# Optimization experiments

Hardware: AMD Instinct MI355X
Metric: run time of the kernel (lower is better)

## Reference

```python
import math
import jax, jax.numpy as jnp
from jax import lax
import numpy as np

D_MODEL = 1024
BATCH = 8
SEQ = 2048
DEPTH = 2
DEC_BATCH = 128
DEC_SEQ = 8
PAST_LEN = 16384

MIX_W = D_MODEL // 2
N_BRANCH = 4
RET_HEADS = 4
RET_DK = MIX_W // RET_HEADS
RET_DV = MIX_W // RET_HEADS
RET_CHUNK = 64
ROPE_BASE = 10000.0
SSD_HEADDIM = 64
SSD_HEADS = MIX_W // SSD_HEADDIM
SSD_GROUPS = 2
SSD_HPG = SSD_HEADS // SSD_GROUPS
SSD_STATE = 128
SSD_CONV = 4
SSD_CHUNK = 64
SSD_CONV_DIM = MIX_W + 2 * SSD_GROUPS * SSD_STATE
HG_HEADS = 4
HG_DK = MIX_W // HG_HEADS
HG_DV = MIX_W // HG_HEADS
HG_CHUNK = 64
S5_GROUP = 16
S5_GROUPS = MIX_W // S5_GROUP
S5_STATE = 64
D_FF = 4 * D_MODEL
GATE_COLS = N_BRANCH * D_MODEL
IN_COLS = 4 * MIX_W + (MIX_W + SSD_CONV_DIM + SSD_HEADS) + 4 * MIX_W + MIX_W + GATE_COLS
EPS = 1e-6


def _rmsnorm(x, g):
    xf = x.astype(jnp.float32)
    y = xf * lax.rsqrt(jnp.mean(xf * xf, axis=-1, keepdims=True) + EPS)
    return (y * g.astype(jnp.float32)).astype(x.dtype)


def _head_groupnorm(o, g):
    mu = jnp.mean(o, axis=-1, keepdims=True)
    var = jnp.mean(jnp.square(o - mu), axis=-1, keepdims=True)
    return (o - mu) * lax.rsqrt(var + EPS) * g.astype(jnp.float32)


def _chunk_len(L, c):
    return c if L % c == 0 else L


def _to_chunks(a, c):
    B, L = a.shape[:2]
    return jnp.moveaxis(a.reshape((B, L // c, c) + a.shape[2:]), 1, 0)


def _from_chunks(a):
    a = jnp.moveaxis(a, 0, 1)
    return a.reshape((a.shape[0], a.shape[1] * a.shape[2]) + a.shape[3:])


def _masked_exp(mask, seg):
    return jnp.where(mask, jnp.exp(jnp.where(mask, seg, 0.0)), 0.0)


def _rope(x, pos):
    half = x.shape[-1] // 2
    inv = ROPE_BASE ** (-jnp.arange(half, dtype=jnp.float32) / half)
    ang = pos.astype(jnp.float32)[:, None] * inv[None, :]
    cos = jnp.cos(ang)[None, :, None, :]
    sin = jnp.sin(ang)[None, :, None, :]
    x1, x2 = x[..., :half], x[..., half:]
    return jnp.concatenate([x1 * cos - x2 * sin, x1 * sin + x2 * cos], axis=-1)


def _retention(q, k, v, pos, s0):
    L = q.shape[1]
    c = _chunk_len(L, RET_CHUNK)
    q = _rope(q, pos)
    k = _rope(k, pos) * (RET_DK ** -0.5)
    log_g = jnp.log(1.0 - 2.0 ** (-5.0 - jnp.arange(RET_HEADS, dtype=jnp.float32)))
    idx = jnp.arange(c, dtype=jnp.float32)
    diff = idx[:, None] - idx[None, :]
    dmat = jnp.where(diff >= 0, jnp.exp(log_g[:, None, None] * jnp.maximum(diff, 0.0)), 0.0)
    q_dec = jnp.exp(log_g[None, :] * (idx[:, None] + 1.0))
    k_dec = jnp.exp(log_g[None, :] * (c - 1.0 - idx[:, None]))
    chunk_dec = jnp.exp(log_g * c)

    def step(S, blk):
        qc, kc, vc = blk
        att = jnp.einsum('bihd,bjhd->bhij', qc, kc) * dmat
        o = jnp.einsum('bhij,bjhe->bihe', att, vc)
        o = o + jnp.einsum('bihd,bhde->bihe', qc * q_dec[None, :, :, None], S)
        S = S * chunk_dec[None, :, None, None] + jnp.einsum('bjhd,bjhe->bhde', kc * k_dec[None, :, :, None], vc)
        return S, o

    S, o = lax.scan(step, s0, (_to_chunks(q, c), _to_chunks(k, c), _to_chunks(v, c)))
    return _from_chunks(o), S


def _causal_conv(xbc, buf, w, b):
    L = xbc.shape[1]
    full = jnp.concatenate([buf, xbc], axis=1)
    w = w.astype(jnp.float32)
    out = b.astype(jnp.float32) + full[:, 0:L] * w[0]
    for j in range(1, SSD_CONV):
        out = out + full[:, j:j + L] * w[j]
    return jax.nn.silu(out), full[:, -(SSD_CONV - 1):]


def _ssd(x, dt_raw, bm, cm, s0, a_log, dt_bias, d_skip):
    L = x.shape[1]
    c = _chunk_len(L, SSD_CHUNK)
    A = -jnp.exp(a_log.astype(jnp.float32))
    dt = jax.nn.softplus(dt_raw + dt_bias.astype(jnp.float32))
    dA = dt * A
    xdt = x * dt[..., None]
    mask = jnp.tril(jnp.ones((c, c), dtype=bool))

    def step(S, blk):
        xdtc, dAc, bc, cc = blk
        cum = jnp.cumsum(dAc, axis=1)
        cum_t = jnp.moveaxis(cum, 1, -1)
        seg = cum_t[..., :, None] - cum_t[..., None, :]
        lmat = _masked_exp(mask, seg)
        cb = jnp.einsum('bign,bjgn->bgij', cc, bc)
        y = jnp.einsum('bgrij,bjgrp->bigrp', cb[:, :, None] * lmat, xdtc)
        y = y + jnp.einsum('bign,bgrpn->bigrp', cc, S) * jnp.exp(cum)[..., None]
        decay_end = jnp.exp(cum[:, -1:] - cum)
        S = S * jnp.exp(cum[:, -1])[..., None, None] + jnp.einsum('bjgn,bjgrp->bgrpn', bc, xdtc * decay_end[..., None])
        return S, y

    S, y = lax.scan(step, s0, tuple(_to_chunks(a, c) for a in (xdt, dA, bm, cm)))
    y = _from_chunks(y) + x * d_skip.astype(jnp.float32)[..., None]
    return y, S


def _hgrn2(q, f_logit, i, lb, s0):
    L = q.shape[1]
    c = _chunk_len(L, HG_CHUNK)
    q = jax.nn.silu(q)
    f = lb + (1.0 - lb) * jax.nn.sigmoid(f_logit)
    log_f = jnp.log(f)
    k = (1.0 - lb) * jax.nn.sigmoid(-f_logit)
    mask = jnp.tril(jnp.ones((c, c), dtype=bool))[:, :, None, None]

    def step(S, blk):
        qc, kc, ic, lfc = blk
        G = jnp.cumsum(lfc, axis=1)
        seg = G[:, :, None] - G[:, None, :]
        dec = _masked_exp(mask, seg)
        att = jnp.einsum('bijhd,bjhd->bhij', qc[:, :, None] * dec, kc)
        o = jnp.einsum('bhij,bjhe->bihe', att, ic)
        o = o + jnp.einsum('bihd,bhde->bihe', qc * jnp.exp(G), S)
        g_last = G[:, -1]
        S = S * jnp.exp(g_last)[..., None] + jnp.einsum('bjhd,bjhe->bhde', kc * jnp.exp(g_last[:, None] - G), ic)
        return S, o

    S, o = lax.scan(step, s0, tuple(_to_chunks(a, c) for a in (q, k, i, log_f)))
    return _from_chunks(o), S


def _cmul(ar, ai, br, bi):
    return ar * br - ai * bi, ar * bi + ai * br


def _s5_combine(e1, e2):
    a1r, a1i, b1r, b1i = e1
    a2r, a2i, b2r, b2i = e2
    ar, ai = _cmul(a2r, a2i, a1r, a1i)
    br, bi = _cmul(a2r, a2i, b1r, b1i)
    return ar, ai, br + b2r, bi + b2i


def _s5(u, h0_re, h0_im, a_re, a_im, b_re, b_im, c_re, c_im, d, log_dt, w_glu):
    B, L = u.shape[:2]
    a_re, a_im, b_re, b_im, c_re, c_im, d, log_dt = (t.astype(jnp.float32) for t in (a_re, a_im, b_re, b_im, c_re, c_im, d, log_dt))
    dt = jnp.exp(log_dt)[:, None]
    mag = jnp.exp(dt * a_re)
    ab_re, ab_im = mag * jnp.cos(dt * a_im), mag * jnp.sin(dt * a_im)
    den = a_re * a_re + a_im * a_im
    n_re, n_im = ab_re - 1.0, ab_im
    f_re = (n_re * a_re + n_im * a_im) / den
    f_im = (n_im * a_re - n_re * a_im) / den
    bb_re = f_re[..., None] * b_re - f_im[..., None] * b_im
    bb_im = f_re[..., None] * b_im + f_im[..., None] * b_re
    bu_re = jnp.einsum('blgm,gpm->blgp', u, bb_re)
    bu_im = jnp.einsum('blgm,gpm->blgp', u, bb_im)
    i_re, i_im = _cmul(ab_re, ab_im, h0_re, h0_im)
    bu_re = bu_re.at[:, 0].add(i_re)
    bu_im = bu_im.at[:, 0].add(i_im)
    a_re_t = jnp.broadcast_to(ab_re, bu_re.shape)
    a_im_t = jnp.broadcast_to(ab_im, bu_im.shape)
    _, _, h_re, h_im = lax.associative_scan(_s5_combine, (a_re_t, a_im_t, bu_re, bu_im), axis=1)
    y = jnp.einsum('gmp,blgp->blgm', c_re, h_re) - jnp.einsum('gmp,blgp->blgm', c_im, h_im) + d * u
    z = jax.nn.gelu(y.reshape(B, L, MIX_W))
    out = z * jax.nn.sigmoid(jnp.matmul(z, w_glu.astype(jnp.float32)))
    return out, h_re[:, -1], h_im[:, -1]


def _layer(x, st, p, lb, pos):
    B, L, _ = x.shape
    h = _rmsnorm(x, p['g_pre_mix'])
    proj = jnp.matmul(h, p['w_in']).astype(jnp.float32)
    sizes = (MIX_W,) * 4 + (MIX_W, SSD_CONV_DIM, SSD_HEADS) + (MIX_W,) * 4 + (MIX_W, GATE_COLS)
    (rq, rk, rv, rg, sz, sxbc, sdt, hq, hf, hi, hg, su, gl) = jnp.split(proj, np.cumsum(sizes)[:-1].tolist(), axis=-1)

    def heads(a, n):
        return a.reshape(B, L, n, a.shape[-1] // n)

    o_ret, s_ret = _retention(heads(rq, RET_HEADS), heads(rk, RET_HEADS), heads(rv, RET_HEADS), pos, st['ret'])
    o_ret = _head_groupnorm(o_ret, p['ret_gn']).reshape(B, L, MIX_W) * jax.nn.silu(rg)

    xbc, conv_new = _causal_conv(sxbc, st['conv'], p['ssd_conv_w'], p['ssd_conv_b'])
    xs, bm, cm = jnp.split(xbc, [MIX_W, MIX_W + SSD_GROUPS * SSD_STATE], axis=-1)
    grp = (SSD_GROUPS, SSD_HPG)
    y, s_ssd = _ssd(xs.reshape(B, L, SSD_GROUPS, SSD_HPG, SSD_HEADDIM), sdt.reshape(B, L, SSD_GROUPS, SSD_HPG),
                    bm.reshape(B, L, SSD_GROUPS, SSD_STATE), cm.reshape(B, L, SSD_GROUPS, SSD_STATE),
                    st['ssd'].reshape(B, SSD_GROUPS, SSD_HPG, SSD_HEADDIM, SSD_STATE),
                    p['ssd_a_log'].reshape(grp), p['ssd_dt_bias'].reshape(grp), p['ssd_d'].reshape(grp))
    y = y.reshape(B, L, MIX_W) * jax.nn.silu(sz)
    o_ssd = _rmsnorm(y.reshape(B, L, SSD_GROUPS, MIX_W // SSD_GROUPS), p['ssd_norm'].reshape(SSD_GROUPS, MIX_W // SSD_GROUPS)).reshape(B, L, MIX_W)
    s_ssd = s_ssd.reshape(B, SSD_HEADS, SSD_HEADDIM, SSD_STATE)

    o_hg, s_hg = _hgrn2(heads(hq, HG_HEADS), heads(hf, HG_HEADS), heads(hi, HG_HEADS), lb.reshape(HG_HEADS, HG_DK), st['hgrn'])
    o_hg = _rmsnorm(o_hg, p['hg_norm']).reshape(B, L, MIX_W) * jax.nn.sigmoid(hg)

# ... rest of the reference not shown
```

## Files before the change

kernel.hip:

```cpp
#include <hip/hip_runtime.h>
#include <hip/hip_cooperative_groups.h>
#include <cstdio>
#include <cstdint>
namespace cg = cooperative_groups;

#ifndef SINGLE_LAUNCH
#define SINGLE_LAUNCH 1
#endif
#ifndef ONLY
#define ONLY -1
#endif
#define EN(k) (ONLY < 0 || ONLY == (k))

typedef unsigned short u16;
using bf16x8 = __attribute__((ext_vector_type(8))) short;
using bf16x4 = __attribute__((ext_vector_type(4))) short;
using f32x4  = __attribute__((ext_vector_type(4))) float;
typedef unsigned u32x4 __attribute__((ext_vector_type(4)));
#define DI __device__ __forceinline__
#define MFMA16(a, b, c) __builtin_amdgcn_mfma_f32_16x16x32_bf16((a), (b), (c), 0, 0, 0)

constexpr int MTOK = 17408;
constexpr int MPR  = 16384;
constexpr int DM   = 1024;
// ... 94 lines not shown
__device__ void phase_convert(const Params& p, char* smem) {
  constexpr int PER = 5472;
  for (int t = blockIdx.x; t < 2 * PER; t += gridDim.x) {
    int l = t / PER, r = t % PER;
    if (r < 2592) {
      int nt = r / 16, kt = r % 16;
      transpose_tile(p.in[12] + (size_t)l * DM * INC, INC, p.wt_in + (size_t)l * NIN * WLD1, WLD1, kt * 64, nt * 64, 1, smem);
    } else if (r < 3616) {
      r -= 2592; int nt = r / 16, kt = r % 16;
      transpose_tile(p.in[33] + (size_t)l * DM * DFF, DFF, p.wt_ff1 + (size_t)l * DFF * WLD1, WLD1, kt * 64, nt * 64, 0, smem);
    } else if (r < 4640) {
      r -= 3616; int nt = r / 64, kt = r % 64;
      transpose_tile(p.in[34] + (size_t)l * DFF * DM, DM, p.wt_ff2 + (size_t)l * DM * WLD4, WLD4, kt * 64, nt * 64, 0, smem);
    } else if (r < 4896) {
      r -= 4640; int nt = r / 16, kt = r % 16;
      transpose_tile(p.in[32] + (size_t)l * DM * DM, DM, p.wt_out + (size_t)l * DM * WLD1, WLD1, kt * 64, nt * 64, 0, smem);
    } else if (r < 5408) {
      r -= 4896; int b = r / 128; r %= 128; int nt = r / 8, kt = r % 8;
      transpose_tile(p.in[31] + (size_t)(l * 4 + b) * 512 * DM, DM, p.wt_br + (size_t)(l * 4 + b) * DM * WLD5, WLD5, kt * 64, nt * 64, 0, smem);
    } else {
      r -= 5408; int nt = r / 8, kt = r % 8;
      transpose_tile(p.in[30] + (size_t)l * 512 * 512, 512, p.wt_glu + (size_t)l * 512 * WLD5, WLD5, kt * 64, nt * 64, 0, smem);
    }
  }
}

__device__ void phase_rownorm(const Params& p, bool from_input, const float* __restrict__ t, const float* __restrict__ gpost,
                              const float* __restrict__ gpre, u16* __restrict__ hout) {
  const int lane = tidq() & 63, w = tidq() >> 6;
  float* xbuf = p.out;
  for (int row = blockIdx.x * 4 + w; row < MTOK; row += gridDim.x * 4) {
    const float* xin = from_input ? (row < MPR ? p.in[0] + (size_t)row * DM : p.in[1] + (size_t)(row - MPR) * DM)
                                  : xbuf + (size_t)row * DM;
    float4 x[4];
#pragma unroll
    for (int k = 0; k < 4; ++k) x[k] = *(const float4*)(xin + lane * 4 + 256 * k);
    if (t) {
      float4 tv[4];
      float ss = 0.f;
#pragma unroll
      for (int k = 0; k < 4; ++k) {
        tv[k] = *(const float4*)(t + (size_t)row * DM + lane * 4 + 256 * k);
        ss += tv[k].x * tv[k].x + tv[k].y * tv[k].y + tv[k].z * tv[k].z + tv[k].w * tv[k].w;
      }
      ss = wave_sum(ss);
      float r = rsqrtf(ss * (1.f / DM) + EPS);
#pragma unroll
      for (int k = 0; k < 4; ++k) {
        float4 g = *(const float4*)(gpost + lane * 4 + 256 * k);
        x[k].x += tv[k].x * r * g.x; x[k].y += tv[k].y * r * g.y; x[k].z += tv[k].z * r * g.z; x[k].w += tv[k].w * r * g.w;
      }
    }
#pragma unroll
    for (int k = 0; k < 4; ++k) *(float4*)(xbuf + (size_t)row * DM + lane * 4 + 256 * k) = x[k];
    if (hout) {
      float ss = 0.f;
#pragma unroll
      for (int k = 0; k < 4; ++k) ss += x[k].x * x[k].x + x[k].y * x[k].y + x[k].z * x[k].z + x[k].w * x[k].w;
      ss = wave_sum(ss);
      float r = rsqrtf(ss * (1.f / DM) + EPS);
#pragma unroll
      for (int k = 0; k < 4; ++k) {
        float4 g = *(const float4*)(gpre + lane * 4 + 256 * k);
        uint2 o;
        o.x = pack2(x[k].x * r * g.x, x[k].y * r * g.y);
        o.y = pack2(x[k].z * r * g.z, x[k].w * r * g.w);
        *(uint2*)(hout + (size_t)row * HLD + lane * 4 + 256 * k) = o;
      }
    }
  }
}

DI int swz(int r, int c) { return r * 128 + ((c ^ ((r >> 1) & 7)) << 4); }

#define GEMM_COMPUTE(AS_) do { const char* as_ = (AS_); const char* bs_ = as_ + 16384; \
  _Pragma("unroll") for (int s_ = 0; s_ < 2; ++s_) { \
    bf16x8 af_[4], bfr_[4]; \
    _Pragma("unroll") for (int i_ = 0; i_ < 4; ++i_) af_[i_] = *(const bf16x8*)(as_ + swz(wm * 64 + i_ * 16 + r16, s_ * 4 + quad)); \
    _Pragma("unroll") for (int j_ = 0; j_ < 4; ++j_) bfr_[j_] = *(const bf16x8*)(bs_ + swz(wn * 64 + j_ * 16 + r16, s_ * 4 + quad)); \
    _Pragma("unroll") for (int i_ = 0; i_ < 4; ++i_) \
      _Pragma("unroll") for (int j_ = 0; j_ < 4; ++j_) acc[i_][j_] = MFMA16(bfr_[j_], af_[i_], acc[i_][j_]); \
  } } while (0)

struct Stage { u32x4 a0, a1, a2, a3, b0, b1, b2, b3; };
DI void gload(Stage& s, const u16* ag, const u16* bg, int lda, int ldb, int kt) {
  s.a0 = *(const u32x4*)(ag + (size_t)0 * 32 * lda + kt * 64);
  s.a1 = *(const u32x4*)(ag + (size_t)1 * 32 * lda + kt * 64);
  s.a2 = *(const u32x4*)(ag + (size_t)2 * 32 * lda + kt * 64);
  s.a3 = *(const u32x4*)(ag + (size_t)3 * 32 * lda + kt * 64);
  s.b0 = *(const u32x4*)(bg + (size_t)0 * 32 * ldb + kt * 64);
  s.b1 = *(const u32x4*)(bg + (size_t)1 * 32 * ldb + kt * 64);
  s.b2 = *(const u32x4*)(bg + (size_t)2 * 32 * ldb + kt * 64);
  s.b3 = *(const u32x4*)(bg + (size_t)3 * 32 * ldb + kt * 64);
}
DI void lwrite(const Stage& s, char* d, int lr, int lc) {
  *(u32x4*)(d + swz(lr, lc)) = s.a0;
  *(u32x4*)(d + swz(lr + 32, lc)) = s.a1;
  *(u32x4*)(d + swz(lr + 64, lc)) = s.a2;
  *(u32x4*)(d + swz(lr + 96, lc)) = s.a3;
  *(u32x4*)(d + 16384 + swz(lr, lc)) = s.b0;
  *(u32x4*)(d + 16384 + swz(lr + 32, lc)) = s.b1;
  *(u32x4*)(d + 16384 + swz(lr + 64, lc)) = s.b2;
  *(u32x4*)(d + 16384 + swz(lr + 96, lc)) = s.b3;
}

template <bool DEEP>
DI void gemm_kloop(f32x4 (&acc)[4][4], const u16* __restrict__ A, int lda, const u16* __restrict__ Bt, int ldb,
                   int K, int m0, int n0, char* smem) {
  const int tid = tidq(), lane = tid & 63, w = tid >> 6, wm = w >> 1, wn = w & 1, r16 = lane & 15, quad = lane >> 4;
  const int lr = tid >> 3, lc = tid & 7;
  const u16* ag = A + (size_t)(m0 + lr) * lda + lc * 8;
  const u16* bg = Bt + (size_t)(n0 + lr) * ldb + lc * 8;
  const int nk = K >> 6;
  Stage s0;
  gload(s0, ag, bg, lda, ldb, 0);
  if (DEEP) {
    Stage s1;
    gload(s1, ag, bg, lda, ldb, 1);
    lwrite(s0, smem, lr, lc);
    __syncthreads();
    for (int kt = 0; kt < nk; kt += 2) {
      if (kt + 2 < nk) gload(s0, ag, bg, lda, ldb, kt + 2);
      GEMM_COMPUTE(smem);
      lwrite(s1, smem + 32768, lr, lc);
      __syncthreads();
      if (kt + 3 < nk) gload(s1, ag, bg, lda, ldb, kt + 3);
      GEMM_COMPUTE(smem + 32768);
      if (kt + 2 < nk) lwrite(s0, smem, lr, lc);
      __syncthreads();
    }
  } else {
    lwrite(s0, smem, lr, lc);
    __syncthreads();
    for (int kt = 0; kt < nk; ++kt) {
      const bool more = (kt + 1 < nk);
      if (more) gload(s0, ag, bg, lda, ldb, kt + 1);
      GEMM_COMPUTE(smem + (kt & 1) * 32768);
      if (more) lwrite(s0, smem + ((kt + 1) & 1) * 32768, lr, lc);
      __syncthreads();
    }
  }
}

DI void zero_acc(f32x4 (&acc)[4][4]) {
#pragma unroll
  for (int i = 0; i < 4; ++i)
#pragma unroll
    for (int j = 0; j < 4; ++j) acc[i][j] = f32x4{0.f, 0.f, 0.f, 0.f};
}

enum { EPI_BF16 = 0, EPI_SIG = 1, EPI_RELU2 = 2, EPI_F32 = 3, EPI_GLU = 4 };

template <int EPI>
DI void gemm_tile(const u16* A, int lda, const u16* Bt, int ldb, int K, int m0, int n0,
                  void* outp, int ldc, const u16* aux, int ldaux, char* smem) {
  f32x4 acc[4][4];
  zero_acc(acc);
  gemm_kloop<true>(acc, A, lda, Bt, ldb, K, m0, n0, smem);
#ifdef VAR_NOSTORE
  if (*(volatile int*)(smem + 65536 + 8) == 1 && acc[0][0][0] != 12345.678f) return;
#endif
  const int lane = tidq() & 63, w = tidq() >> 6, wm = w >> 1, wn = w & 1, r16 = lane & 15, quad = lane >> 4;
#pragma unroll
  for (int i = 0; i < 4; ++i) {
    const int m = m0 + wm * 64 + i * 16 + r16;
#pragma unroll
    for (int j = 0; j < 4; ++j) {
      const int n = n0 + wn * 64 + j * 16 + quad * 4;
      f32x4 v = acc[i][j];
      if (EPI == EPI_F32) {
        *(float4*)((float*)outp + (size_t)m * ldc + n) = make_float4(v[0], v[1], v[2], v[3]);
      } else {
        if (EPI == EPI_SIG) {
#pragma unroll
          for (int x = 0; x < 4; ++x) v[x] = sigmoidf_(v[x]);
        } else if (EPI == EPI_RELU2) {
#pragma unroll
          for (int x = 0; x < 4; ++x) { float r = fmaxf(v[x], 0.f); v[x] = r * r; }
        } else if (EPI == EPI_GLU) {
          uint2 zz = *(const uint2*)(aux + (size_t)m * ldaux + n);
          v[0] = bf2f((u16)(zz.x & 0xffff)) * sigmoidf_(v[0]);
          v[1] = bf2f((u16)(zz.x >> 16)) * sigmoidf_(v[1]);
          v[2] = bf2f((u16)(zz.y & 0xffff)) * sigmoidf_(v[2]);
          v[3] = bf2f((u16)(zz.y >> 16)) * sigmoidf_(v[3]);
        }
        uint2 o; o.x = pack2(v[0], v[1]); o.y = pack2(v[2], v[3]);
        *(uint2*)((u16*)outp + (size_t)m * ldc + n) = o;
      }
    }
  }
}

DI void merge_tile(const Params& p, int l, int m0, int n0, char* smem) {
  f32x4 macc[4][4];
  zero_acc(macc);
  const int lane = tidq() & 63, w = tidq() >> 6, wm = w >> 1, wn = w & 1, r16 = lane & 15, quad = lane >> 4;
  const u16* gates = p.pbuf;
  for (int b = 0; b < 4; ++b) {
    f32x4 acc[4][4];
    zero_acc(acc);
    gemm_kloop<false>(acc, p.obuf + b * 512, OLD, p.wt_br + (size_t)(l * 4 + b) * DM * WLD5, WLD5, 512, m0, n0, smem);
#pragma unroll
    for (int i = 0; i < 4; ++i) {
      const int m = m0 + wm * 64 + i * 16 + r16;
#pragma unroll
      for (int j = 0; j < 4; ++j) {
        const int n = n0 + wn * 64 + j * 16 + quad * 4;
        uint2 gg = *(const uint2*)(gates + (size_t)m * 4096 + b * 1024 + n);
        macc[i][j][0] += bf2f((u16)(gg.x & 0xffff)) * acc[i][j][0];
        macc[i][j][1] += bf2f((u16)(gg.x >> 16)) * acc[i][j][1];
        macc[i][j][2] += bf2f((u16)(gg.y & 0xffff)) * acc[i][j][2];
        macc[i][j][3] += bf2f((u16)(gg.y >> 16)) * acc[i][j][3];
      }
    }
  }
#pragma unroll
  for (int i = 0; i < 4; ++i) {
    const int m = m0 + wm * 64 + i * 16 + r16;
#pragma unroll
    for (int j = 0; j < 4; ++j) {
      const int n = n0 + wn * 64 + j * 16 + quad * 4;
      uint2 o; o.x = pack2(macc[i][j][0], macc[i][j][1]); o.y = pack2(macc[i][j][2], macc[i][j][3]);
      *(uint2*)(p.hb + (size_t)m * HLD + n) = o;
    }
  }
}

constexpr int QS = 136;
constexpr int TS = 20;
constexpr int OFS = 260;

template <int MODE>
__device__ void run_chain(const Params& p, int l, int seq, int sub, int seg, int pass, char* smem) {
  constexpr int NE = 2;
  const int tid = tidq(), lane = tid & 63, w = tid >> 6, r16 = lane & 15, quad = lane >> 4;
  const bool prompt = seq < 8;
  const int bidx = prompt ? seq : seq - 8;
  const int NB = prompt ? 8 : 128;
  const int L = prompt ? 2048 : 8;
  const int row0 = prompt ? seq * 2048 : MPR + (seq - 8) * 8;
  const int pos0 = prompt ? 0 : 16384;
  const int cps = p.cps;
  const int ch_begin = prompt ? seg * cps : 0;
  const int ch_end = prompt ? ch_begin + cps : 1;
  const bool light = prompt && (pass == 1);
  const bool last_seg = !prompt || (seg == p.nseg - 1);
  const int cid = seq * 12 + MODE * 4 + sub;

  u16* Qa = (u16*)smem;
  u16* Ka = (u16*)(smem + 4352);
  u16* KuT = (u16*)(smem + 8704);
  u16* VaT = (u16*)(smem + 13824);
  u16* VuT = (MODE == 1) ? (u16*)(smem + 24064) : VaT;
  float* Of = (float*)(smem + 34304);
  u16* Raw = (u16*)(smem + 34304);
  u16* Xc = (u16*)(smem + 50944);
  float* tot = (float*)(smem + 55040);
  float* cdec = (float*)(smem + 59136);
  float* dtl = (float*)(smem + 59392);
  float* rsc = (float*)(smem + 59648);
  float* clast = (float*)(smem + 60160);
  float* segacc = (float*)(smem + 60176);

  const float* sin_ = nullptr;
  float* sout = nullptr;
  if (MODE == 0) {
    if (!prompt) sin_ = p.in[2] + (((size_t)l * 128 + bidx) * 4 + sub) * 16384;
    sout = p.out + (prompt ? p.o_ret_p : p.o_ret_s) + (((size_t)l * NB + bidx) * 4 + sub) * 16384;
  } else if (MODE == 2) {
    if (!prompt) sin_ = p.in[5] + (((size_t)l * 128 + bidx) * 4 + sub) * 16384;
    sout = p.out + (prompt ? p.o_hg_p : p.o_hg_s) + (((size_t)l * NB + bidx) * 4 + sub) * 16384;
  } else {
    if (!prompt) sin_ = p.in[3] + (((size_t)l * 128 + bidx) * 8 + sub * 2 + (w >> 1)) * 8192;
    sout = p.out + (prompt ? p.o_ssd_p : p.o_ssd_s) + (((size_t)l * NB + bidx) * 8 + sub * 2 + (w >> 1)) * 8192;
  }

  float lg = 0.f;
  if (MODE == 0) lg = log1pf(-exp2f(-5.f - (float)sub));

  int sbase = (MODE == 1) ? (((w & 1) * 32 + r16) * 128 + quad * 4) : (quad * 512 + w * 32 + r16);
  asm volatile("" : "+v"(sbase));
  f32x4 S[8][NE];
#pragma unroll
  for (int t = 0; t < 8; ++t)
#pragma unroll
    for (int u = 0; u < NE; ++u) {
      if (sin_) {
        if (MODE == 1) {
          S[t][u] = *(const f32x4*)(sin_ + sbase + u * 2048 + t * 16);
        } else {
#pragma unroll
          for (int jj = 0; jj < 4; ++jj) S[t][u][jj] = sin_[sbase + t * 2048 + jj * 128 + u * 16];
        }
      } else {
        S[t][u] = f32x4{0.f, 0.f, 0.f, 0.f};
      }
    }
  if (prompt && pass == 2) {
    for (int r = 0; r < seg; ++r) {
      const uint2* sl = (const uint2*)(p.slocal + (size_t)(cid * (p.nseg - 1) + r) * 16384) + tid;
      const float* sd = p.segdec + (size_t)(cid * 7 + r) * 128;
      float dsc = 1.f;
      if (MODE == 0) dsc = __expf(lg * (float)(16 * cps));
      if (MODE == 1) dsc = __expf(sd[w >> 1]);
#pragma unroll
      for (int t = 0; t < 8; ++t) {
        f32x4 dv = f32x4{dsc, dsc, dsc, dsc};
        if (MODE == 2) {
          f32x4 lv = *(const f32x4*)(sd + t * 16 + quad * 4);
          dv = f32x4{__expf(lv[0]), __expf(lv[1]), __expf(lv[2]), __expf(lv[3])};
        }
#pragma unroll
        for (int u = 0; u < NE; ++u) {
          uint2 pk = sl[(t * NE + u) * 256];
          S[t][u][0] = S[t][u][0] * dv[0] + bf2f((u16)(pk.x & 0xffff));
          S[t][u][1] = S[t][u][1] * dv[1] + bf2f((u16)(pk.x >> 16));
          S[t][u][2] = S[t][u][2] * dv[2] + bf2f((u16)(pk.y & 0xffff));
          S[t][u][3] = S[t][u][3] * dv[3] + bf2f((u16)(pk.y >> 16));
        }
      }
    }
  }

  float lbv = 0.f;
  float hg_tot = 0.f;
  float cprev[2][3];
  float cw[2][4], cb[2];
  int ccidx[2];
  float dt_bias = 0.f, dt_A = 0.f;
  float rinv = 0.f, rcD = 1.f, rsD = 0.f;
  const int gg = sub >> 1, pair = sub & 1;
  if (MODE == 0) {
    rinv = exp2f(-(float)(tid & 63) * (13.287712379549449f / 64.f));
    rsD = __sinf(rinv); rcD = __cosf(rinv);
  }
  if (MODE == 2) {
    if (l == 1) {
      float a0 = p.in[20][sub * 128 + (tid & 127)], a1 = p.in[20][512 + sub * 128 + (tid & 127)];
      float mx = fmaxf(a0, a1);
      float e0 = __expf(a0 - mx), e1 = __expf(a1 - mx);
      lbv = e1 / (e0 + e1);
    }
// ... 475 lines not shown
    const uint4 cur = nxt;
    nxt = z4;
    if (ch + 1 < ch_end && lane < 32) nxt = *(const uint4*)(ubase + (size_t)(ch + 1) * 16 * NP);
    if (lane < 32) *(uint4*)(Us + ut * 16 + uh * 8) = cur;
    __syncthreads();
    bf16x8 Uop = bf16x8{0, 0, 0, 0, 0, 0, 0, 0};
    if (quad < 2) Uop = *(const bf16x8*)(Us + r16 * 16 + quad * 8);
    f32x4 bu[8];
#pragma unroll
    for (int nt = 0; nt < 8; ++nt) bu[nt] = MFMA16(Uop, Bop[nt], (f32x4{0.f, 0.f, 0.f, 0.f}));
    float Er[4], Ei[4];
#pragma unroll
    for (int i = 0; i < 4; ++i) {
      float xr = 0.f, xi = 0.f;
#pragma unroll
      for (int jj = 0; jj < 4; ++jj) {
        const float nr = Ar[0][i] * xr - Ai[0][i] * xi + bu[i][jj];
        const float ni = Ar[0][i] * xi + Ai[0][i] * xr + bu[4 + i][jj];
        xr = nr; xi = ni;
        bu[i][jj] = xr; bu[4 + i][jj] = xi;
      }
      Er[i] = xr; Ei[i] = xi;
    }
    float cr[4], ci[4];
#pragma unroll
    for (int i = 0; i < 4; ++i) { cr[i] = hr[i]; ci[i] = hi[i]; }
#pragma unroll
    for (int k = 0; k < 4; ++k) {
#pragma unroll
      for (int i = 0; i < 4; ++i) {
        const float er = __shfl(Er[i], r16 + 16 * k), ei = __shfl(Ei[i], r16 + 16 * k);
        const float nr = Ar[3][i] * hr[i] - Ai[3][i] * hi[i] + er;
        const float ni = Ar[3][i] * hi[i] + Ai[3][i] * hr[i] + ei;
        if (k * 4 < nvalid) { hr[i] = nr; hi[i] = ni; }
        if (k < quad) { cr[i] = nr; ci[i] = ni; }
      }
    }
    if (!light) {
#pragma unroll
      for (int i = 0; i < 4; ++i)
#pragma unroll
        for (int jj = 0; jj < 4; ++jj) {
          const float vr = bu[i][jj] + Ar[jj][i] * cr[i] - Ai[jj][i] * ci[i];
          const float vi = bu[4 + i][jj] + Ar[jj][i] * ci[i] + Ai[jj][i] * cr[i];
          Hs[(quad * 4 + jj) * 136 + i * 16 + r16] = f2bf(vr);
          Hs[(quad * 4 + jj) * 136 + 64 + i * 16 + r16] = f2bf(vi);
        }
      __syncthreads();
      f32x4 ya = f32x4{0.f, 0.f, 0.f, 0.f};
#pragma unroll
      for (int s = 0; s < 4; ++s) {
        const bf16x8 bh = *(const bf16x8*)(Hs + r16 * 136 + s * 32 + quad * 8);
        ya = MFMA16(Cop[s], bh, ya);
      }
      const uint2 uu = *(const uint2*)(Us + r16 * 16 + quad * 4);
      const float u0 = bf2f((u16)(uu.x & 0xffff)), u1 = bf2f((u16)(uu.x >> 16));
      const float u2 = bf2f((u16)(uu.y & 0xffff)), u3 = bf2f((u16)(uu.y >> 16));
      const float z0 = gelu_tanh(ya[0] + Dm[0] * u0), z1 = gelu_tanh(ya[1] + Dm[1] * u1);
      const float z2 = gelu_tanh(ya[2] + Dm[2] * u2), z3 = gelu_tanh(ya[3] + Dm[3] * u3);
      if (r16 < nvalid)
        *(uint2*)(p.zs5 + (size_t)(row0 + ch * 16 + r16) * ZLD + g * 16 + quad * 4) = make_uint2(pack2(z0, z1), pack2(z2, z3));
    }
    __syncthreads();
  }
  if (light) {
    if (quad == 0) {
      float* hl = p.hlocal + ((size_t)((seq * 32 + g) * 7 + seg)) * 128;
#pragma unroll
      for (int i = 0; i < 4; ++i) { hl[i * 16 + r16] = hr[i]; hl[64 + i * 16 + r16] = hi[i]; }
    }
  } else if (last_seg) {
    if (quad == 0) {
      float* o_r = p.out + (prompt ? p.o_s5r_p : p.o_s5r_s) + ((size_t)(l * NB + bidx) * 32 + g) * 64;
      float* o_i = p.out + (prompt ? p.o_s5i_p : p.o_s5i_s) + ((size_t)(l * NB + bidx) * 32 + g) * 64;
#pragma unroll
      for (int i = 0; i < 4; ++i) { o_r[i * 16 + r16] = hr[i]; o_i[i * 16 + r16] = hi[i]; }
    }
  }
}

__device__ void phase_mixers(const Params& p, int l, int pass, char* smem, int visit) {
  int* s_item = (int*)(smem + 65536);
  unsigned* cnt = p.counters + l * 64 + (pass - 1) * 32 + visit * 16;
  const int nseg = p.nseg;
  const int ns1 = nseg - 1;
  const int n_chain = (pass == 1) ? 96 * ns1 : 96 * nseg;
  const int n_s5 = (pass == 1) ? 64 * ns1 : 64 * nseg;
  const int n_items = n_chain + n_s5 + ((pass == 1) ? 128 * 20 : 0);
  for (;;) {
    if (tidq() == 0) *s_item = (int)atomicAdd(cnt, 1u);
    __syncthreads();
    const int item = *s_item;
    __syncthreads();
    if (item >= n_items) break;
    int mode, seq, sub, seg = 0;
    const int per = (pass == 1) ? ns1 : nseg;
    if (item < n_chain) {
      const int c = item / per; seg = item % per;
      const int kind = c >> 5, r = c & 31;
      seq = r >> 2; sub = r & 3;
      mode = (kind == 0) ? 1 : ((kind == 1) ? 2 : 0);
    } else if (item < n_chain + n_s5) {
      const int k = item - n_chain;
      const int c = k / per; seg = k % per;
      mode = 3; seq = c >> 3; sub = c & 7;
    } else {
      int k = item - n_chain - n_s5; int b = k / 20; sub = k % 20; seq = 8 + b;
      if (sub < 4) mode = 1;
      else if (sub < 8) { mode = 0; sub -= 4; }
      else if (sub < 12) { mode = 2; sub -= 8; }
      else { mode = 3; sub -= 12; }
    }
    const int ps = (seq >= 8) ? 2 : pass;
    if (mode == 0) { if (EN(2) || ONLY == 20) run_chain<0>(p, l, seq, sub, seg, ps, smem); }
    else if (mode == 1) { if (EN(2) || ONLY == 21) run_chain<1>(p, l, seq, sub, seg, ps, smem); }
    else if (mode == 2) { if (EN(2) || ONLY == 22) run_chain<2>(p, l, seq, sub, seg, ps, smem); }
    else { if (EN(2) || ONLY == 23) run_s5(p, l, seq, sub, seg, ps, smem); }
    __syncthreads();
  }
}

DI bool tile_at(int i, int T, int& t) {
  const int bpx = gridDim.x >> 3;
  t = ((blockIdx.x & 7) + 8 * i) * bpx + (blockIdx.x >> 3);
  return t < T;
}
DI void tile_mn(int t, int nN, int& m0, int& n0) {
  const int per = 8 * nN;
  const int grp = t / per, r = t - grp * per;
  m0 = (grp * 8 + (r & 7)) * 128;
  n0 = (r >> 3) * 128;
}

__device__ void run_phase(const Params& p, int ph, char* smem, int visit) {
  constexpr int NMT = MTOK / 128;
  if (ph == 0) {
    if (EN(9)) phase_convert(p, smem);
    if (EN(0)) phase_rownorm(p, true, nullptr, nullptr, p.in[8], p.hb);
    return;
  }
  if (ph == NPHASE - 1) {
    if (EN(10)) phase_rownorm(p, false, p.tbuf, p.in[11] + 1 * DM, nullptr, nullptr);
    return;
  }
  const int l = (ph <= 9) ? 0 : 1, s0_ = (ph <= 9) ? ph : ph - 10;
  const int s = (s0_ <= 2) ? s0_ : s0_ - 1;
  switch (s) {
    case 0:
      if (!EN(0)) break;
      phase_rownorm(p, false, p.tbuf, p.in[11] + (l - 1) * DM, p.in[8] + l * DM, p.hb);
      break;
    case 1: if (EN(1)) {
      constexpr int NN = NP / 128;
      int t, m0, n0;
      for (int i = 0; tile_at(i, NMT * NN, t); ++i) {
        tile_mn(t, NN, m0, n0);
        gemm_tile<EPI_BF16>(p.hb, HLD, p.wt_in + (size_t)l * NIN * WLD1, WLD1, DM, m0, n0, p.pbuf, NP, nullptr, 0, smem);
      }
    } break;
    case 2: if (EN(2) || (ONLY >= 20 && ONLY <= 23)) phase_mixers(p, l, (s0_ == 2) ? 1 : 2, smem, visit); break;
    case 3: if (EN(3)) {
      constexpr int NG = 32, NGLU = 4;
      {
        const int lane = tidq() & 63, w = tidq() >> 6;
        for (int row = blockIdx.x * 4 + w; row < MTOK; row += gridDim.x * 4) {
          const float4 sq = *(const float4*)(p.ssq + (size_t)row * 4);
          const float ms = (lane < 32) ? (sq.x + sq.y) : (sq.z + sq.w);
          const float r = rsqrtf(ms * (1.f / 256.f) + EPS);
          u16* ptr = p.obuf + (size_t)row * OLD + 512 + lane * 8;
          uint4 v = *(const uint4*)ptr;
          const float* gn = p.in[19] + l * 512 + lane * 8;
          unsigned vw[4] = {v.x, v.y, v.z, v.w};
          unsigned ow[4];
#pragma unroll
          for (int x = 0; x < 4; ++x)
            ow[x] = pack2(bf2f((u16)(vw[x] & 0xffff)) * r * gn[2 * x], bf2f((u16)(vw[x] >> 16)) * r * gn[2 * x + 1]);
          *(uint4*)ptr = make_uint4(ow[0], ow[1], ow[2], ow[3]);
        }
      }
      int t, m0, n0;
      for (int i = 0; tile_at(i, NMT * (NG + NGLU), t); ++i) {
        if (t < NMT * NG) {
          tile_mn(t, NG, m0, n0);
          gemm_tile<EPI_SIG>(p.hb, HLD, p.wt_in + ((size_t)l * NIN + NP) * WLD1, WLD1, DM, m0, n0, p.pbuf, 4096, nullptr, 0, smem);
        } else {
          tile_mn(t - NMT * NG, NGLU, m0, n0);
          gemm_tile<EPI_GLU>(p.zs5, ZLD, p.wt_glu + (size_t)l * 512 * WLD5, WLD5, 512, m0, n0,
                             p.obuf + 1536, OLD, p.zs5, ZLD, smem);
        }
      }
    } break;
    case 4:
      if (EN(4)) {
        int t, m0, n0;
        for (int i = 0; tile_at(i, NMT * 8, t); ++i) { tile_mn(t, 8, m0, n0); merge_tile(p, l, m0, n0, smem); }
      }
      break;
    case 5:
      if (EN(5)) {
        int t, m0, n0;
        for (int i = 0; tile_at(i, NMT * 8, t); ++i) {
          tile_mn(t, 8, m0, n0);
          gemm_tile<EPI_F32>(p.hb, HLD, p.wt_out + (size_t)l * DM * WLD1, WLD1, DM, m0, n0, p.tbuf, DM, nullptr, 0, smem);
        }
      }
      break;
    case 6:
      if (EN(6)) phase_rownorm(p, false, p.tbuf, p.in[9] + l * DM, p.in[10] + l * DM, p.hb);
      break;
    case 7:
      if (EN(7)) {
        int t, m0, n0;
        for (int i = 0; tile_at(i, NMT * 32, t); ++i) {
          tile_mn(t, 32, m0, n0);
          gemm_tile<EPI_RELU2>(p.hb, HLD, p.wt_ff1 + (size_t)l * DFF * WLD1, WLD1, DM, m0, n0, p.pbuf, ULD, nullptr, 0, smem);
        }
      }
      break;
    case 8:
      if (EN(8)) {
        int t, m0, n0;
        for (int i = 0; tile_at(i, NMT * 8, t); ++i) {
          tile_mn(t, 8, m0, n0);
          gemm_tile<EPI_F32>(p.pbuf, ULD, p.wt_ff2 + (size_t)l * DM * WLD4, WLD4, DFF, m0, n0, p.tbuf, DM, nullptr, 0, smem);
        }
      }
      break;
  }
}

#ifndef DUP_S
#define DUP_S -1
#endif
#define XB_TMO      128
#define XB_XCNT(j)  (256  + 64 * (j))
#define XB_XSUB(j)  (1280 + 64 * (j))
#define XB_XGEN(j)  (2304 + 64 * (j))
#define XB_TOP      3328
#define XB_TOPGEN   3392
#define XCD_BAR_WORDS 3456
#define XB_SPIN_CAP (1u << 22)
#define LAS __attribute__((address_space(3)))
DI unsigned xb_ld(unsigned* p)              { return __hip_atomic_load(p, __ATOMIC_RELAXED, __HIP_MEMORY_SCOPE_AGENT); }
DI unsigned xb_add(unsigned* p, unsigned v) { return __hip_atomic_fetch_add(p, v, __ATOMIC_RELAXED, __HIP_MEMORY_SCOPE_AGENT); }
DI unsigned xb_xcc_id() { return (unsigned)__builtin_amdgcn_s_getreg((3 << 11) | 20) & 0xFu; }
#define XB_SPIN(cond, bar) do { unsigned _sp = 0; while (cond) { __builtin_amdgcn_s_sleep(1); \
    if ((++_sp & 255u) == 0u) { if (xb_ld(&(bar)[XB_TMO])) break; if (_sp > XB_SPIN_CAP) { atomicAdd(&(bar)[XB_TMO], 1u); break; } } } } while (0)
struct XcdBarrier { unsigned* bar; unsigned x; volatile LAS unsigned* st; };
DI XcdBarrier xcd_barrier_post(unsigned* bar, volatile LAS unsigned* st) {
  XcdBarrier b; b.bar = bar; b.x = xb_xcc_id(); b.st = st;
  if (threadIdx.x == 0) (void)xb_add(&bar[XB_XCNT(b.x)], 1u);
  return b;
}
DI void xcd_barrier_complete(unsigned* bar, unsigned x, unsigned& nloc, unsigned& nx) {
  const unsigned G = gridDim.x * gridDim.y * gridDim.z;
  unsigned sum, cnt, mine, sp = 0u;
  for (;;) {
    sum = 0u; cnt = 0u; mine = 0u;
#pragma unroll
    for (unsigned j = 0; j < 16; ++j) { const unsigned c = xb_ld(&bar[XB_XCNT(j)]); sum += c; cnt += (c > 0u) ? 1u : 0u; mine = (j == x) ? c : mine; }
    if (sum == G) break;
    __builtin_amdgcn_s_sleep(1);
    if ((++sp & 255u) == 0u) { if (xb_ld(&bar[XB_TMO])) break; if (sp > XB_SPIN_CAP) { atomicAdd(&bar[XB_TMO], 1u); break; } }
  }
  nloc = mine > 0u ? mine : 1u; nx = cnt > 0u ? cnt : 1u;
}
DI void xcd_barrier(const XcdBarrier& b) {
  asm volatile("s_waitcnt vmcnt(0)" ::: "memory");
  __syncthreads();
  if (threadIdx.x == 0) {
    unsigned* bar = b.bar;
    __builtin_amdgcn_s_waitcnt(0);
    unsigned nloc = b.st[0], nx = b.st[1];
    if (nloc == 0u) { xcd_barrier_complete(bar, b.x, nloc, nx); b.st[0] = nloc; b.st[1] = nx; }
    const unsigned old = xb_add(&bar[XB_XSUB(b.x)], 1u);
    const unsigned gen = old / nloc;
    if (old + 1u == (gen + 1u) * nloc) {
      __builtin_amdgcn_fence(__ATOMIC_RELEASE, "agent");
      asm volatile("s_waitcnt vmcnt(0)" ::: "memory");
      const unsigned og = xb_add(&bar[XB_TOP], 1u);
      const unsigned tg = og / nx;
      if (og + 1u == (tg + 1u) * nx) xb_add(&bar[XB_TOPGEN], 1u);
      else XB_SPIN(xb_ld(&bar[XB_TOPGEN]) == tg, bar);
      __builtin_amdgcn_fence(__ATOMIC_ACQUIRE, "agent");
      xb_add(&bar[XB_XGEN(b.x)], 1u);
      asm volatile("s_waitcnt vmcnt(0)" ::: "memory");
    } else {
      XB_SPIN(xb_ld(&bar[XB_XGEN(b.x)]) == gen, bar);
      __builtin_amdgcn_fence(__ATOMIC_ACQUIRE, "agent");
      asm volatile("s_waitcnt vmcnt(0)" ::: "memory");
    }
  }
  __syncthreads();
}

__global__ void __launch_bounds__(256, 2) mega_kernel(Params p, int ph_lo, int ph_hi) {
  __shared__ __attribute__((aligned(16))) char smem[65536 + 32];
  volatile LAS unsigned* st = (volatile LAS unsigned*)(&smem[65536 + 16]);
  if (threadIdx.x == 0) { st[0] = 0u; st[1] = 0u; }
  __syncthreads();
  const XcdBarrier xb = xcd_barrier_post(p.bar, st);
  for (int ph = ph_lo; ph < ph_hi; ++ph) {
    if (ph > ph_lo) xcd_barrier(xb);
    if (ph_hi < 0) cg::this_grid().sync();
    const int reps = (DUP_S >= 0 && ph == DUP_S) ? 2 : 1;
    for (int r = 0; r < reps; ++r) {
      if (r) xcd_barrier(xb);
#ifdef VAR_NOSTORE
      if (tidq() == 0) *(volatile int*)(smem + 65536 + 8) = r;
      __syncthreads();
#endif
      run_phase(p, ph, smem, r);
    }
  }
}

extern "C" void kernel_launch(void* const* d_in, const int* in_sizes, int n_in, void* d_out, int out_size,
                              void* d_ws, size_t ws_size, hipStream_t stream) {
  Params p{};
  for (int i = 0; i < 35; ++i) p.in[i] = (const float*)d_in[i];
  p.out = (float*)d_out;
  char* ws = (char*)d_ws;
  size_t off = 0;
  auto take = [&](size_t bytes) { char* r = ws + off; off += (bytes + 255) & ~(size_t)255; return r; };
  p.wt_in  = (u16*)take((size_t)2 * NIN * WLD1 * 2);
  p.wt_ff1 = (u16*)take((size_t)2 * DFF * WLD1 * 2);
  p.wt_ff2 = (u16*)take((size_t)2 * DM * WLD4 * 2);
  p.wt_br  = (u16*)take((size_t)2 * 4 * DM * WLD5 * 2);
  p.wt_out = (u16*)take((size_t)2 * DM * WLD1 * 2);
  p.wt_glu = (u16*)take((size_t)2 * 512 * WLD5 * 2);
  p.hb     = (u16*)take((size_t)MTOK * HLD * 2);
  p.pbuf   = (u16*)take((size_t)MTOK * NP * 2);
  p.obuf   = (u16*)take((size_t)MTOK * OLD * 2);
  p.zs5    = (u16*)take((size_t)MTOK * ZLD * 2);
  p.counters = (unsigned*)take(4096);
  p.bar = (unsigned*)take(16384);
  p.ssq = (float*)take((size_t)MTOK * 4 * 4);
  p.segdec = (float*)take((size_t)96 * 7 * 128 * 4);
  p.hlocal = (float*)take((size_t)8 * 32 * 7 * 128 * 4);
  p.nseg = 8;
  if (off + (size_t)96 * 7 * 32768 > ws_size) p.nseg = 4;
  p.cps = 128 / p.nseg;
  p.slocal = (u16*)take((size_t)96 * (p.nseg - 1) * 32768);
  p.tbuf = (float*)(p.pbuf + (size_t)MTOK * ULD);
  if (off > ws_size) { fprintf(stderr, "workspace too small: need %zu have %zu\n", off, ws_size); return; }
  size_t o = (size_t)MTOK * DM;
  p.o_ret_p = o;  o += (size_t)2 * 8 * 65536;
  p.o_ret_s = o;  o += (size_t)2 * 128 * 65536;
  p.o_ssd_p = o;  o += (size_t)2 * 8 * 65536;
  p.o_ssd_s = o;  o += (size_t)2 * 128 * 65536;
  p.o_conv_p = o; o += (size_t)2 * 8 * 3 * 1024;
  p.o_conv_s = o; o += (size_t)2 * 128 * 3 * 1024;
  p.o_hg_p = o;   o += (size_t)2 * 8 * 65536;
  p.o_hg_s = o;   o += (size_t)2 * 128 * 65536;
  p.o_s5r_p = o;  o += (size_t)2 * 8 * 2048;
  p.o_s5r_s = o;  o += (size_t)2 * 128 * 2048;
  p.o_s5i_p = o;  o += (size_t)2 * 8 * 2048;
  p.o_s5i_s = o;  o += (size_t)2 * 128 * 2048;

  static int grid_blocks = 0;
  if (!grid_blocks) {
    int dev = 0, cus = 0, per_cu = 0;
    hipGetDevice(&dev);
    hipDeviceGetAttribute(&cus, hipDeviceAttributeMultiprocessorCount, dev);
    hipOccupancyMaxActiveBlocksPerMultiprocessor(&per_cu, mega_kernel, 256, 0);
    if (per_cu > 2) per_cu = 2;
    if (per_cu < 1) per_cu = 1;
    grid_blocks = cus * per_cu;
  }
  hipMemsetAsync(p.counters, 0, 4096 + 16384, stream);
#if SINGLE_LAUNCH
  int lo = 0, hi = NPHASE;
  void* args[] = {&p, &lo, &hi};
  hipError_t e = hipLaunchCooperativeKernel((void*)mega_kernel, dim3(grid_blocks), dim3(256), args, 0, stream);
  if (e != hipSuccess) fprintf(stderr, "cooperative launch failed: %s (grid %d)\n", hipGetErrorString(e), grid_blocks);
#else
  for (int ph = 0; ph < NPHASE; ++ph)
    hipLaunchKernelGGL(mega_kernel, dim3(grid_blocks), dim3(256), 0, stream, p, ph, ph + 1);
// ... 3 lines not shown
```

Measured before the change: 4.123 ms.

## Stream GEMM tiles with cross-tile prefetch of next tile's first K-slices

Replaces the per-tile GEMM routine with a persistent streaming loop that prefetches the next tile's first two K-slices while finishing the current tile, using a fixed two-buffer LDS ping-pong. The epilogue now zeroes the accumulators in place. This hides the pipeline fill and drain at each tile boundary in the persistent-block GEMM phases. It changes the gate/GLU phase from one interleaved tile list into two sequential streams, which may alter load balance. It also requires K to be a multiple of 128.

```diff
diff --git a/kernel.hip b/kernel.hip
--- a/kernel.hip
+++ b/kernel.hip
@@ -270,14 +270,7 @@
 enum { EPI_BF16 = 0, EPI_SIG = 1, EPI_RELU2 = 2, EPI_F32 = 3, EPI_GLU = 4 };
 
 template <int EPI>
-DI void gemm_tile(const u16* A, int lda, const u16* Bt, int ldb, int K, int m0, int n0,
-                  void* outp, int ldc, const u16* aux, int ldaux, char* smem) {
-  f32x4 acc[4][4];
-  zero_acc(acc);
-  gemm_kloop<true>(acc, A, lda, Bt, ldb, K, m0, n0, smem);
-#ifdef VAR_NOSTORE
-  if (*(volatile int*)(smem + 65536 + 8) == 1 && acc[0][0][0] != 12345.678f) return;
-#endif
+DI void gemm_epilogue(f32x4 (&acc)[4][4], int m0, int n0, void* outp, int ldc, const u16* aux, int ldaux) {
   const int lane = tidq() & 63, w = tidq() >> 6, wm = w >> 1, wn = w & 1, r16 = lane & 15, quad = lane >> 4;
 #pragma unroll
   for (int i = 0; i < 4; ++i) {
@@ -305,7 +298,54 @@
         uint2 o; o.x = pack2(v[0], v[1]); o.y = pack2(v[2], v[3]);
         *(uint2*)((u16*)outp + (size_t)m * ldc + n) = o;
       }
-    }
+      acc[i][j] = f32x4{0.f, 0.f, 0.f, 0.f};
+    }
+  }
+}
+
+DI bool tile_at(int i, int T, int& t);
+DI void tile_mn(int t, int nN, int& m0, int& n0);
+
+template <int EPI>
+DI void gemm_stream(const u16* __restrict__ A, int lda, const u16* __restrict__ Bt, int ldb, int K, int nN, int T,
+                    void* outp, int ldc, const u16* aux, int ldaux, char* smem) {
+  const int tid = tidq(), lane = tid & 63, w = tid >> 6, wm = w >> 1, wn = w & 1, r16 = lane & 15, quad = lane >> 4;
+  const int lr = tid >> 3, lc = tid & 7;
+  asm volatile("" : "+s"(lda), "+s"(ldb), "+s"(K));
+  const int nk = K >> 6;
+  int t, m0, n0, m1 = 0, n1 = 0;
+  if (!tile_at(0, T, t)) return;
+  tile_mn(t, nN, m0, n0);
+  const size_t aoff = (size_t)lr * lda + lc * 8, boff = (size_t)lr * ldb + lc * 8;
+  const u16* ag = A + (size_t)m0 * lda + aoff;
+  const u16* bg = Bt + (size_t)n0 * ldb + boff;
+  f32x4 acc[4][4];
+  zero_acc(acc);
+  Stage s0, s1;
+  gload(s0, ag, bg, lda, ldb, 0);
+  gload(s1, ag, bg, lda, ldb, 1);
+  lwrite(s0, smem, lr, lc);
+  __syncthreads();
+  for (int i = 0;; ++i) {
+    const bool has_next = tile_at(i + 1, T, t);
+    if (has_next) tile_mn(t, nN, m1, n1);
+    const u16* agn = A + (size_t)m1 * lda + aoff;
+    const u16* bgn = Bt + (size_t)n1 * ldb + boff;
+    for (int kt = 0; kt < nk; kt += 2) {
+      if (kt + 2 < nk) gload(s0, ag, bg, lda, ldb, kt + 2);
+      else if (has_next) gload(s0, agn, bgn, lda, ldb, 0);
+      GEMM_COMPUTE(smem);
+      lwrite(s1, smem + 32768, lr, lc);
+      __syncthreads();
+      if (kt + 2 < nk) gload(s1, ag, bg, lda, ldb, kt + 3);
+      else if (has_next) gload(s1, agn, bgn, lda, ldb, 1);
+      GEMM_COMPUTE(smem + 32768);
+      if (kt + 2 < nk || has_next) lwrite(s0, smem, lr, lc);
+      __syncthreads();
+    }
+    gemm_epilogue<EPI>(acc, m0, n0, outp, ldc, aux, ldaux);
+    if (!has_next) break;
+    m0 = m1; n0 = n1; ag = agn; bg = bgn;
   }
 }
 
@@ -1087,11 +1127,7 @@
       break;
     case 1: if (EN(1)) {
       constexpr int NN = NP / 128;
-      int t, m0, n0;
-      for (int i = 0; tile_at(i, NMT * NN, t); ++i) {
-        tile_mn(t, NN, m0, n0);
-        gemm_tile<EPI_BF16>(p.hb, HLD, p.wt_in + (size_t)l * NIN * WLD1, WLD1, DM, m0, n0, p.pbuf, NP, nullptr, 0, smem);
-      }
+      gemm_stream<EPI_BF16>(p.hb, HLD, p.wt_in + (size_t)l * NIN * WLD1, WLD1, DM, NN, NMT * NN, p.pbuf, NP, nullptr, 0, smem);
     } break;
     case 2: if (EN(2) || (ONLY >= 20 && ONLY <= 23)) phase_mixers(p, l, (s0_ == 2) ? 1 : 2, smem, visit); break;
     case 3: if (EN(3)) {
@@ -1113,17 +1149,9 @@
           *(uint4*)ptr = make_uint4(ow[0], ow[1], ow[2], ow[3]);
         }
       }
-      int t, m0, n0;
-      for (int i = 0; tile_at(i, NMT * (NG + NGLU), t); ++i) {
-        if (t < NMT * NG) {
-          tile_mn(t, NG, m0, n0);
-          gemm_tile<EPI_SIG>(p.hb, HLD, p.wt_in + ((size_t)l * NIN + NP) * WLD1, WLD1, DM, m0, n0, p.pbuf, 4096, nullptr, 0, smem);
-        } else {
-          tile_mn(t - NMT * NG, NGLU, m0, n0);
-          gemm_tile<EPI_GLU>(p.zs5, ZLD, p.wt_glu + (size_t)l * 512 * WLD5, WLD5, 512, m0, n0,
-                             p.obuf + 1536, OLD, p.zs5, ZLD, smem);
-        }
-      }
+      gemm_stream<EPI_SIG>(p.hb, HLD, p.wt_in + ((size_t)l * NIN + NP) * WLD1, WLD1, DM, NG, NMT * NG, p.pbuf, 4096, nullptr, 0, smem);
+      gemm_stream<EPI_GLU>(p.zs5, ZLD, p.wt_glu + (size_t)l * 512 * WLD5, WLD5, 512, NGLU, NMT * NGLU,
+                           p.obuf + 1536, OLD, p.zs5, ZLD, smem);
     } break;
     case 4:
       if (EN(4)) {
@@ -1133,11 +1161,7 @@
       break;
     case 5:
       if (EN(5)) {
-        int t, m0, n0;
-        for (int i = 0; tile_at(i, NMT * 8, t); ++i) {
-          tile_mn(t, 8, m0, n0);
-          gemm_tile<EPI_F32>(p.hb, HLD, p.wt_out + (size_t)l * DM * WLD1, WLD1, DM, m0, n0, p.tbuf, DM, nullptr, 0, smem);
-        }
+        gemm_stream<EPI_F32>(p.hb, HLD, p.wt_out + (size_t)l * DM * WLD1, WLD1, DM, 8, NMT * 8, p.tbuf, DM, nullptr, 0, smem);
       }
       break;
     case 6:
@@ -1145,20 +1169,12 @@
       break;
     case 7:
       if (EN(7)) {
-        int t, m0, n0;
-        for (int i = 0; tile_at(i, NMT * 32, t); ++i) {
-          tile_mn(t, 32, m0, n0);
-          gemm_tile<EPI_RELU2>(p.hb, HLD, p.wt_ff1 + (size_t)l * DFF * WLD1, WLD1, DM, m0, n0, p.pbuf, ULD, nullptr, 0, smem);
-        }
+        gemm_stream<EPI_RELU2>(p.hb, HLD, p.wt_ff1 + (size_t)l * DFF * WLD1, WLD1, DM, 32, NMT * 32, p.pbuf, ULD, nullptr, 0, smem);
       }
       break;
     case 8:
       if (EN(8)) {
-        int t, m0, n0;
-        for (int i = 0; tile_at(i, NMT * 8, t); ++i) {
-          tile_mn(t, 8, m0, n0);
-          gemm_tile<EPI_F32>(p.pbuf, ULD, p.wt_ff2 + (size_t)l * DM * WLD4, WLD4, DFF, m0, n0, p.tbuf, DM, nullptr, 0, smem);
-        }
+        gemm_stream<EPI_F32>(p.pbuf, ULD, p.wt_ff2 + (size_t)l * DM * WLD4, WLD4, DFF, 8, NMT * 8, p.tbuf, DM, nullptr, 0, smem);
       }
       break;
   }
```

After: 3.985 ms. -3.4%, faster.
